# Kernel optimization log

Measured on AMD Instinct MI355X. Metric: run time of the kernel, lower is better.

Reference implementation:

```python
import math
import jax, jax.numpy as jnp
from jax import lax
import numpy as np

D_MODEL = 2048
BATCH = 4
SEQ = 4096
DEPTH = 4

GRID_W = 64
CTX_LEN = 256
N_MIXERS = 3
N_GA = len(range(0, DEPTH, N_MIXERS))
N_RT = len(range(1, DEPTH, N_MIXERS))
N_DF = len(range(2, DEPTH, N_MIXERS))

EPS = 1e-6
NEG_INF = -1e30
ROPE_THETA = 10000.0
BLOCK = 128

GA_HD = 128
GA_HEADS = D_MODEL // GA_HD
GA_KV = GA_HEADS // 4
GA_GROUP = GA_HEADS // GA_KV
WINDOW = 128

RT_HEADS = 8
RT_QK = D_MODEL // RT_HEADS
RT_V = 2 * RT_QK
CHUNK = 128

DF_HD = 128
DF_HEADS = D_MODEL // (2 * DF_HD)

D_FF = 256 * math.ceil(8 * D_MODEL / (3 * 256))
CONV_W = 3


def rms_norm(x, g):
    xf = x.astype(jnp.float32)
    y = xf * lax.rsqrt(jnp.mean(xf * xf, -1, keepdims=True) + EPS)
    return (y * g.astype(jnp.float32)).astype(x.dtype)


def head_group_norm(o, g):
    mu = jnp.mean(o, -1, keepdims=True)
    d = o - mu
    var = jnp.mean(d * d, -1, keepdims=True)
    return d * lax.rsqrt(var + EPS) * g.astype(jnp.float32).reshape(o.shape[2:])


def modulate(h, shift, scale):
    return h * (1 + scale) + shift


def adaln(cond, w, b):
    m = jax.nn.silu(cond) @ w + b
    return jnp.split(m, 6, -1)


def rope(x, cos, sin):
    half = x.shape[-1] // 2
    xf = x.astype(jnp.float32)
    x1, x2 = xf[..., :half], xf[..., half:]
    return jnp.concatenate([x1 * cos - x2 * sin, x1 * sin + x2 * cos], -1).astype(x.dtype)


def axial_rope_tables(rows_count, head_dim):
    rows = jnp.repeat(jnp.arange(rows_count), GRID_W).astype(jnp.float32)
    cols = jnp.tile(jnp.arange(GRID_W), rows_count).astype(jnp.float32)
    n_freq = head_dim // 4
    inv = ROPE_THETA ** (-jnp.arange(n_freq, dtype=jnp.float32) / n_freq)
    ang = jnp.concatenate([rows[:, None] * inv, cols[:, None] * inv], -1)
    return jnp.cos(ang), jnp.sin(ang)


def linear_rope_tables(n_tokens, head_dim):
    half = head_dim // 2
    inv = ROPE_THETA ** (-jnp.arange(half, dtype=jnp.float32) / half)
    ang = jnp.arange(n_tokens, dtype=jnp.float32)[:, None] * inv
    return jnp.cos(ang), jnp.sin(ang)


def joint_softmax(parts, sink=None):
    m = parts[0].max(-1, keepdims=True)
    for p in parts[1:]:
        m = jnp.maximum(m, p.max(-1, keepdims=True))
    if sink is not None:
        m = jnp.maximum(m, sink)
    es = [jnp.exp(p - m) for p in parts]
    den = sum(e.sum(-1, keepdims=True) for e in es)
    if sink is not None:
        den = den + jnp.exp(sink - m)
    return [e / den for e in es]


def windowed_gqa_mixer(h_lat, h_ctx, wqkv, sink, qk_g, wo, cos, sin, need_ctx):
    B, S, _ = h_lat.shape
    G = GA_GROUP
    scale = GA_HD ** -0.5

    def project(h):
        n = h.shape[1]
        q, k, v = jnp.split(h @ wqkv, [GA_HEADS * GA_HD, (GA_HEADS + GA_KV) * GA_HD], -1)
        q = rms_norm(q.reshape(B, n, GA_KV, G, GA_HD), qk_g[0]) * scale
        k = rms_norm(k.reshape(B, n, GA_KV, GA_HD), qk_g[1])
        return q, k, v.reshape(B, n, GA_KV, GA_HD)

    qc, kc, vc = project(h_ctx)
    ql, kl, vl = project(h_lat)
    ql = rope(ql, cos[:, None, None], sin[:, None, None])
    kl = rope(kl, cos[:, None], sin[:, None])
    sink_b = sink.astype(jnp.float32).reshape(GA_KV, G)[:, :, None, None]

    nb = S // BLOCK
    qb = ql.reshape(B, nb, BLOCK, GA_KV, G, GA_HD)

    def band(t):
        tp = jnp.pad(t, ((0, 0), (BLOCK, BLOCK), (0, 0), (0, 0))).reshape(B, nb + 2, BLOCK, *t.shape[2:])
        return jnp.concatenate([tp[:, :-2], tp[:, 1:-1], tp[:, 2:]], axis=2)

    kw, vw = band(kl), band(vl)
    qpos = jnp.arange(S).reshape(nb, BLOCK)[:, :, None]
    kpos = (jnp.arange(nb)[:, None] * BLOCK - BLOCK + jnp.arange(3 * BLOCK)[None, :])[:, None, :]
    mask = (jnp.abs(kpos - qpos) <= WINDOW) & (kpos >= 0) & (kpos < S)
    s_loc = jnp.einsum("bcingd,bcjnd->bcngij", qb, kw).astype(jnp.float32)
    s_loc = jnp.where(mask[None, :, None, None], s_loc, NEG_INF)
    s_ctx = jnp.einsum("bcingd,bjnd->bcngij", qb, kc).astype(jnp.float32)
    p_loc, p_ctx = joint_softmax([s_loc, s_ctx], sink_b)
    o = (jnp.einsum("bcngij,bcjnd->bcingd", p_loc.astype(vw.dtype), vw)
         + jnp.einsum("bcngij,bjnd->bcingd", p_ctx.astype(vc.dtype), vc))
    y_lat = o.reshape(B, S, GA_HEADS * GA_HD) @ wo

    y_ctx = None
    if need_ctx:
        s = jnp.einsum("bingd,bjnd->bngij", qc, kc).astype(jnp.float32)
        (p,) = joint_softmax([s], sink_b)
        oc = jnp.einsum("bngij,bjnd->bingd", p.astype(vc.dtype), vc)
        y_ctx = oc.reshape(B, h_ctx.shape[1], GA_HEADS * GA_HD) @ wo
    return y_lat, y_ctx


def retention_scan(q, k, v, log_gamma, state0):
    B, N, H, dk = q.shape
    dv = v.shape[-1]
    nc = N // CHUNK
    pos = jnp.arange(CHUNK, dtype=jnp.float32)
    rel = pos[:, None] - pos[None, :]
    lg = log_gamma.astype(jnp.float32)
    decay_mask = jnp.where(rel >= 0, jnp.exp(lg[:, None, None] * jnp.maximum(rel, 0.0)), 0.0)
    q_decay = jnp.exp(lg[:, None] * (pos + 1))[:, :, None]
    k_decay = jnp.exp(lg[:, None] * (CHUNK - 1 - pos))[:, :, None]
    chunk_decay = jnp.exp(lg * CHUNK)[:, None, None]

    def to_chunks(t):
        return t.reshape(B, nc, CHUNK, H, t.shape[-1]).transpose(1, 0, 3, 2, 4)

    def step(state, inp):
        qi, ki, vi = inp
        inner = jnp.einsum("bhid,bhjd->bhij", qi, ki) * decay_mask
        o = (jnp.einsum("bhij,bhje->bhie", inner, vi)
             + jnp.einsum("bhid,bhde->bhie", qi, state) * q_decay)
        state = state * chunk_decay + jnp.einsum("bhjd,bhje->bhde", ki * k_decay, vi)
        return state, o

    state, o = lax.scan(step, state0, (to_chunks(q), to_chunks(k), to_chunks(v)))
    return o.transpose(1, 0, 3, 2, 4).reshape(B, N, H, dv), state


def retention_mixer(h_lat, h_ctx, w_in, decay_logit, gn_g, wo, cos, sin, need_ctx):
    B, S, _ = h_lat.shape
    QK, V = RT_HEADS * RT_QK, RT_HEADS * RT_V

    def project(h):
        n = h.shape[1]
        q, k, v, gf, gb = jnp.split(h @ w_in, [QK, 2 * QK, 2 * QK + V, 2 * QK + 2 * V], -1)
        q = q.reshape(B, n, RT_HEADS, RT_QK) * (RT_QK ** -0.5)
        return q, k.reshape(B, n, RT_HEADS, RT_QK), v.reshape(B, n, RT_HEADS, RT_V), gf, gb

    log_gamma = jax.nn.log_sigmoid(decay_logit.astype(jnp.float32))
    qc, kc, vc, gfc, gbc = project(h_ctx)
    ql, kl, vl, gfl, gbl = project(h_lat)
    ql = rope(ql, cos[:, None], sin[:, None])
    kl = rope(kl, cos[:, None], sin[:, None])
    flip = lambda t: jnp.flip(t, 1)
    zero = jnp.zeros((B, RT_HEADS, RT_QK, RT_V), jnp.float32)

    oc_f, st_f = retention_scan(qc, kc, vc, log_gamma[0], zero)
    oc_b, st_b = retention_scan(flip(qc), flip(kc), flip(vc), log_gamma[1], zero)
    ol_f, _ = retention_scan(ql, kl, vl, log_gamma[0], st_f)
    ol_b, _ = retention_scan(flip(ql), flip(kl), flip(vl), log_gamma[1], st_b)

    def combine(of, ob, gf, gb):
        n = of.shape[1]
        yf = head_group_norm(of, gn_g[0]).reshape(B, n, V).astype(gf.dtype)
        yb = head_group_norm(ob, gn_g[1]).reshape(B, n, V).astype(gb.dtype)
        return (jax.nn.silu(gf) * yf + jax.nn.silu(gb) * yb) @ wo

    y_lat = combine(ol_f, flip(ol_b), gfl, gbl)
    y_ctx = combine(oc_f, flip(oc_b), gfc, gbc) if need_ctx else None
    return y_lat, y_ctx


def diff_attention_mixer(h_lat, h_ctx, wqkv, lam, qk_g, subln_g, wo, cos, sin, lambda_init, need_ctx):
    B, S, _ = h_lat.shape
    scale = DF_HD ** -0.5

    def project(h):
        n = h.shape[1]
        q, k, v = jnp.split(h @ wqkv, [2 * DF_HEADS * DF_HD, 4 * DF_HEADS * DF_HD], -1)
        q = rms_norm(q.reshape(B, n, DF_HEADS, 2, DF_HD), qk_g[0]) * scale
        k = rms_norm(k.reshape(B, n, DF_HEADS, 2, DF_HD), qk_g[1])
        return q, k, v.reshape(B, n, DF_HEADS, 2 * DF_HD)

    lam_f = lam.astype(jnp.float32)
    lmbda = jnp.exp(jnp.sum(lam_f[0] * lam_f[1])) - jnp.exp(jnp.sum(lam_f[2] * lam_f[3])) + lambda_init

    def attend(q, k_parts, v_parts):
        s = [jnp.einsum("bihrd,bjhrd->bhrij", q, kp).astype(jnp.float32) for kp in k_parts]
        probs = joint_softmax(s)
        return sum(jnp.einsum("bhij,bjhe->bihe", (p[:, :, 0] - lmbda * p[:, :, 1]).astype(vp.dtype), vp)
                   for p, vp in zip(probs, v_parts))

    def finish(o):
        o = rms_norm(o, subln_g) * (1.0 - lambda_init)
        return o.reshape(B, o.shape[1], DF_HEADS * 2 * DF_HD) @ wo

    qc, kc, vc = project(h_ctx)
    ql, kl, vl = project(h_lat)
    ql = rope(ql, cos[:, None, None], sin[:, None, None])
    kl = rope(kl, cos[:, None, None], sin[:, None, None])

    nb = S // BLOCK
    qb = ql.reshape(B, nb, BLOCK, DF_HEADS, 2, DF_HD).transpose(1, 0, 2, 3, 4, 5)
    o = lax.map(lambda qblk: attend(qblk, [kl, kc], [vl, vc]), qb)
    y_lat = finish(o.transpose(1, 0, 2, 3, 4).reshape(B, S, DF_HEADS, 2 * DF_HD))
    y_ctx = finish(attend(qc, [kc], [vc])) if need_ctx else None
    return y_lat, y_ctx


def conv_ffn(h, w_in, conv_w, conv_b, w_out):
    u = h @ w_in
    n = u.shape[1]
    pad = CONV_W // 2
    up = jnp.pad(u, ((0, 0), (pad, pad), (0, 0)))
    u = conv_b + sum(up[:, t:t + n] * conv_w[t] for t in range(CONV_W))
    a, b = jnp.split(u, 2, -1)
    return (jax.nn.silu(a) * b) @ w_out


def setup_inputs(seed: int = 0) -> dict:
    key = jax.random.key(seed)
    ks = iter(jax.random.split(key, 32))
    f32 = jnp.float32
    D = D_MODEL

    def nrm(shape, s):
        return jax.random.normal(next(ks), shape, f32) * s

    gamma0 = 1.0 - 2.0 ** (-5.0 - np.arange(RT_HEADS))
    decay_init = jnp.asarray(np.log(gamma0 / (1.0 - gamma0)), f32)
    ga_q = GA_HEADS * GA_HD
    return {
        "x": nrm((BATCH, SEQ, D), 1.0),
        "c": nrm((BATCH, D), 1.0),
        "ctx": nrm((BATCH, CTX_LEN, D), 1.0),
        "c_ctx": nrm((D,), 1.0),
        "mod_w": nrm((DEPTH, D, 6 * D), 0.5 * D ** -0.5),
        "mod_b": nrm((DEPTH, 6 * D), 0.02),
        "norm_g": 1.0 + nrm((DEPTH, 2, D), 0.02),
        "ffn_w_in": nrm((DEPTH, D, 2 * D_FF), D ** -0.5),
        "ffn_conv_w": nrm((DEPTH, CONV_W, 2 * D_FF), CONV_W ** -0.5),
        "ffn_conv_b": nrm((DEPTH, 2 * D_FF), 0.02),
# ... rest of the reference not shown
```

## Files before the change

### kernel.hip

```cpp
#include <hip/hip_runtime.h>
#include <hip/hip_bf16.h>
#include <cstdio>
#include <cstdint>
namespace pg8 {
#define PG8_LAS __attribute__((address_space(3)))
typedef unsigned short bf16_t;
typedef short bf16x8 __attribute__((ext_vector_type(8)));
typedef float f32x4 __attribute__((ext_vector_type(4)));
typedef unsigned u32x4 __attribute__((ext_vector_type(4)));
__device__ __forceinline__ int tid_of(int wave) { int t = (wave << 6) | (int)__builtin_amdgcn_mbcnt_hi(~0u, __builtin_amdgcn_mbcnt_lo(~0u, 0u)); asm volatile("" : "+v"(t)); return t; }
constexpr int BM = 256, BK = 64, HALF = 128, HTB = HALF * BK * 2  , STAGE_BYTES = 8 * HTB, NXCD = 8, WGM = 4;

__host__ __device__ __forceinline__ int lds_byte(int r, int c) { const int st = (r >> 4) * 2 + (c >> 5), rr = r & 15, cc = c & 31, ob = rr * 64 + cc * 2; return st * 1024 + (ob ^ (((ob >> 9) & 1) << 5)); }
__host__ __device__ __forceinline__ void stage_rc(int b, int& R, int& C) { const int st = b / 1024, sb = b % 1024, swz = sb ^ (((sb >> 9) & 1) << 5); R = (st >> 1) * 16 + swz / 64; C = (st & 1) * 32 + (swz % 64) / 2; }
__host__ __device__ __forceinline__ int perm32(int rho) { const int n = rho >> 4, i = rho & 15; return 8 * (i >> 2) + 4 * n + (i & 3); }

struct Unit { int pm, pn, k0, nt, aux; };
struct Gemm { const bf16_t* A; const bf16_t* Bt; int M, N, K; };
struct StaticOrder {
    int nM, nN, nwg, G, c, lat_only, ntk, split;
    __host__ __device__ void init(int nM_, int N, int K, int G_, int c_, int lat_only_, int split_) { nM = nM_; nN = N / BM; nwg = nM * nN; G = G_; c = c_; lat_only = lat_only_; ntk = K / BK; split = split_; }
    __host__ __device__ int kslice(int ks) const { return 2 * ((ks * (ntk / 2)) / 8); }
    __host__ __device__ bool next(int i, Unit& u) const {
        const long L = (long)i * G + c;
// ... 420 lines not shown

__device__ __forceinline__ void xcd_barrier(const XcdBarrier& b) {
    asm volatile("s_waitcnt vmcnt(0)" ::: "memory");
    __syncthreads();
    if (pg8::tid_of(b.wv) == 0) {
        unsigned* bar = b.bar;
        __builtin_amdgcn_s_waitcnt(0);
        unsigned nloc = b.st[0], nx = b.st[1];
        if (nloc == 0u) { xcd_barrier_complete(bar, b.x, nloc, nx); b.st[0] = nloc; b.st[1] = nx; }
        const unsigned old = xb_add(&bar[XB_XSUB(b.x)], 1u);
        const unsigned gen = old / nloc;
        if (old + 1u == (gen + 1u) * nloc) {
            __builtin_amdgcn_fence(__ATOMIC_RELEASE, "agent");
            asm volatile("s_waitcnt vmcnt(0)" ::: "memory");
            const unsigned og = xb_add(&bar[XB_TOP], 1u);
            const unsigned tg = og / nx;
            if (og + 1u == (tg + 1u) * nx) xb_add(&bar[XB_TOPGEN], 1u);
            else XB_SPIN(xb_ld(&bar[XB_TOPGEN]) == tg, bar);
            __builtin_amdgcn_fence(__ATOMIC_ACQUIRE, "agent");
            xb_add(&bar[XB_XGEN(b.x)], 1u);
            asm volatile("s_waitcnt vmcnt(0)" ::: "memory");
        } else {
            XB_SPIN(xb_ld(&bar[XB_XGEN(b.x)]) == gen, bar);
            __builtin_amdgcn_fence(__ATOMIC_ACQUIRE, "agent");
            asm volatile("s_waitcnt vmcnt(0)" ::: "memory");
        }
    }
    __syncthreads();
}
constexpr int NWAVES = 8, NTHR = 512;
constexpr int DM = 2048, NB = 4, SEQ = 4096, CTXL = 256, RPB = SEQ + CTXL  , MROWS = NB * RPB  ;
constexpr int DFF = 5632, DFF2 = 2 * DFF, DEPTH = 4, MODW = 6 * DM  ;
constexpr int GA_N = 3072, RT_N = 16384, DF_N = 6144, RT_V = 4096;
constexpr float EPS = 1e-6f;
constexpr size_t MiB = 1u << 20;
constexpr size_t WS_CTL = 0, CTL_ZERO_BYTES = 1 * MiB;
constexpr size_t WS_MOD = 16 * MiB;
constexpr size_t WS_W_FFN_IN = 17 * MiB;
constexpr size_t WS_W_FFN_OUT = 193 * MiB;
constexpr size_t WS_W_GA_QKV = 281 * MiB;
constexpr size_t WS_W_GA_WO = 305 * MiB;
constexpr size_t WS_W_RT_IN = 321 * MiB;
constexpr size_t WS_W_RT_WO = 385 * MiB;
constexpr size_t WS_W_DF_QKV = 401 * MiB;
constexpr size_t WS_W_DF_WO = 425 * MiB;
constexpr size_t WS_H = 433 * MiB;
constexpr size_t WS_ABUF = 569 * MiB;
constexpr size_t WS_PROJ = 637 * MiB;
constexpr size_t WS_OBUF = 1181 * MiB;
constexpr size_t WS_XBUF = 1368 * MiB, WS_MODP = WS_XBUF;
constexpr size_t WS_ROPE = 1504 * MiB;
constexpr size_t WS_ROPE_RT = 1506 * MiB;
constexpr size_t WS_END = 1510 * MiB;
constexpr int PART_G = 256, PART_GEMM = 208;
constexpr int CW_DQ_NEXT = 64, CW_DQ_DONE = 128;
constexpr unsigned DQ_STOP_AT = 17;
constexpr int MOD_KS = 32;
constexpr int CW_BAR = 4096;
constexpr int RING_BYTES = 131072, MISC_OFF = RING_BYTES + 320, LDS_BYTES = 147456;
struct Frame {
    LAS unsigned char* lds;
    volatile LAS unsigned* MISC;
    gu32* ctl;
    int tid, lane, wave, G, bid, gw, NGW;
};
struct Args { const float* in[24]; float* out; unsigned char* ws; int ph_lo, ph_hi; };

struct TrDesc { const float* W; bf16* WT; int K, N, item, abpair, qkcols, hd; };
__device__ __forceinline__ void tr_load(f32x4 (&wv)[8], const TrDesc& d, int lane) {
    const int nblk = d.N / 32, kb = d.item / nblk, nb = d.item % nblk, k0 = 64 * kb, n0 = 32 * nb;
    const int r8 = lane >> 3, c4 = (lane & 7) * 4;
#pragma unroll
    for (int i = 0; i < 8; ++i) wv[i] = __builtin_nontemporal_load((const GAS f32x4*)(d.W + (size_t)(k0 + 8 * i + r8) * d.N + n0 + c4));
}
__device__ __forceinline__ void tr_finish(const f32x4 (&wv)[8], const TrDesc& d, LAS float* scr, int lane) {
    const int nblk = d.N / 32, kb = d.item / nblk, nb = d.item % nblk, k0 = 64 * kb, n0 = 32 * nb;
    { const int r8 = lane >> 3, c4 = (lane & 7) * 4;
#pragma unroll
      for (int i = 0; i < 8; ++i) { LAS float* q = scr + (8 * i + r8) * 33 + c4; q[0] = wv[i].x; q[1] = wv[i].y; q[2] = wv[i].z; q[3] = wv[i].w; } }
    LDS_WAIT(); asm volatile("" ::: "memory");
    const int c = lane & 7;
#pragma unroll
    for (int j = 0; j < 4; ++j) { const int n = (lane >> 3) + 8 * j; const LAS float* s = scr + (8 * c) * 33 + n;
        v4u o; o.x = pk2(s[0 * 33], s[1 * 33]); o.y = pk2(s[2 * 33], s[3 * 33]); o.z = pk2(s[4 * 33], s[5 * 33]); o.w = pk2(s[6 * 33], s[7 * 33]);
        int drow = n0 + n; if (drow < d.qkcols) { const int dd = drow & (d.hd - 1), hh = d.hd >> 1; drow = (drow & ~(d.hd - 1)) + (dd < hh ? 2 * dd : 2 * (dd - hh) + 1); }
        if (d.abpair) { const int cc = drow < 5632 ? drow : drow - 5632; drow = (cc >> 7) * 256 + (cc & 127) + (drow < 5632 ? 0 : 128); }
        __builtin_nontemporal_store(o, (GAS v4u*)(d.WT + (size_t)drow * d.K + k0 + 8 * c)); }
    LDS_WAIT(); asm volatile("" ::: "memory");
}
constexpr int WI_FI = (DM / 64) * (DFF2 / 32), WI_FO = (DFF / 64) * (DM / 32), WI_GQ = (DM / 64) * (GA_N / 32), WI_GO = (DM / 64) * (DM / 32),
              WI_RI = (DM / 64) * (RT_N / 32), WI_RO = (RT_V / 64) * (DM / 32), WI_DQ = (DM / 64) * (DF_N / 32), WI_DO = (DM / 64) * (DM / 32);
constexpr int W_EARLY = WI_GQ + WI_GO, W_NITEMS = 4 * WI_FI + 4 * WI_FO + 2 * WI_GQ + 2 * WI_GO + WI_RI + WI_RO + WI_DQ + WI_DO;
__device__ __forceinline__ TrDesc p0_weight_desc(const Args& a, int r) {
    unsigned char* ws = a.ws;
    if (r < WI_GQ) return TrDesc{a.in[11], (bf16*)(ws + WS_W_GA_QKV), DM, GA_N, r, 0, 2560, 128}; r -= WI_GQ;
    if (r < WI_GO) return TrDesc{a.in[14], (bf16*)(ws + WS_W_GA_WO), DM, DM, r, 0, 0, 128}; r -= WI_GO;
    if (r < 4 * WI_FI) { const int l = r / WI_FI; return TrDesc{a.in[7] + (size_t)l * DM * DFF2, (bf16*)(ws + WS_W_FFN_IN) + (size_t)l * DFF2 * DM, DM, DFF2, r % WI_FI, 1, 0, 128}; } r -= 4 * WI_FI;
    if (r < 4 * WI_FO) { const int l = r / WI_FO; return TrDesc{a.in[10] + (size_t)l * DFF * DM, (bf16*)(ws + WS_W_FFN_OUT) + (size_t)l * DM * DFF, DFF, DM, r % WI_FO, 0, 0, 128}; } r -= 4 * WI_FO;
    if (r < WI_RI) return TrDesc{a.in[15], (bf16*)(ws + WS_W_RT_IN), DM, RT_N, r, 0, 4096, 256}; r -= WI_RI;
    if (r < WI_RO) return TrDesc{a.in[18], (bf16*)(ws + WS_W_RT_WO), RT_V, DM, r, 0, 0, 128}; r -= WI_RO;
    if (r < WI_DQ) return TrDesc{a.in[19], (bf16*)(ws + WS_W_DF_QKV), DM, DF_N, r, 0, 4096, 128}; r -= WI_DQ;
    if (r < WI_DO) return TrDesc{a.in[23], (bf16*)(ws + WS_W_DF_WO), DM, DM, r, 0, 0, 128}; r -= WI_DO;
    if (r < WI_GQ) return TrDesc{a.in[11] + (size_t)DM * GA_N, (bf16*)(ws + WS_W_GA_QKV) + (size_t)GA_N * DM, DM, GA_N, r, 0, 2560, 128}; r -= WI_GQ;
    return TrDesc{a.in[14] + (size_t)DM * DM, (bf16*)(ws + WS_W_GA_WO) + (size_t)DM * DM, DM, DM, r, 0, 0, 128};
}
__device__ __forceinline__ void p0_weight_item(const Args& a, LAS float* scr, int r, int lane) { const TrDesc d = p0_weight_desc(a, r); f32x4 wv[8]; tr_load(wv, d, lane); tr_finish(wv, d, scr, lane); }
__device__ __forceinline__ void dq_work(Frame& F0, const Args& a, bool until_gemm) {
    Frame F = F0; F.tid = opaque_tid(F0.wave); F.lane = F.tid & 63;
    if (F.G != PART_G) return;
    LAS float* scr = (LAS float*)(F.lds + F.wave * 16384);
    unsigned* ctl = (unsigned*)F.ctl;
    constexpr unsigned NDEF = (unsigned)(W_NITEMS - W_EARLY);
    if (!until_gemm) {
        unsigned r0 = 0u; if (F.lane == 0) r0 = xb_ld(&ctl[CW_DQ_NEXT]); r0 = (unsigned)__builtin_amdgcn_readfirstlane((int)r0);
        for (unsigned it = r0 + (unsigned)F.gw; it < NDEF; it += (unsigned)F.NGW) p0_weight_item(a, scr, W_EARLY + (int)it, F.lane);
        return;
    }
    static_assert(NDEF % 2u == 0u, "pairs");
    unsigned pa = 0u, pb = 0u; if (F.lane == 0) { pa = xb_add(&ctl[CW_DQ_NEXT], 2u); pb = xb_add(&ctl[CW_DQ_NEXT], 2u); }
    pa = (unsigned)__builtin_amdgcn_readfirstlane((int)pa); pb = (unsigned)__builtin_amdgcn_readfirstlane((int)pb);
    unsigned seen = 0u;
    f32x4 wvA[8], wvB[8]; TrDesc dA, dB;
    if (pa < NDEF) { dA = p0_weight_desc(a, W_EARLY + (int)pa); dB = p0_weight_desc(a, W_EARLY + (int)pa + 1); tr_load(wvA, dA, F.lane); tr_load(wvB, dB, F.lane); }
    while (pa < NDEF) {
        const bool stop = until_gemm && seen >= DQ_STOP_AT;
        unsigned nn = NDEF, dn = 0u;
        if (!stop && pb < NDEF && F.lane == 0) { nn = xb_add(&ctl[CW_DQ_NEXT], 2u); if (until_gemm) dn = xb_ld(&ctl[CW_DQ_DONE]); }
        tr_finish(wvA, dA, scr, F.lane);
        if (pb < NDEF) { dA = p0_weight_desc(a, W_EARLY + (int)pb); tr_load(wvA, dA, F.lane); }
        tr_finish(wvB, dB, scr, F.lane);
        if (pb < NDEF) { dB = p0_weight_desc(a, W_EARLY + (int)pb + 1); tr_load(wvB, dB, F.lane); }
        pa = pb; pb = (unsigned)__builtin_amdgcn_readfirstlane((int)nn); seen = (unsigned)__builtin_amdgcn_readfirstlane((int)dn);
    }
}
__device__ __forceinline__ void p0_prologue(Frame& F0, const Args& a) {
    Frame F = F0; F.tid = opaque_tid(F0.wave); F.lane = F.tid & 63;
    unsigned char* ws = a.ws;
    {
        LAS float* tab = (LAS float*)F.lds;
        for (int i = F.tid; i < 2048 * 5; i += NTHR) { const int v = i / 2048, k = i % 2048; const float x = (v < 4) ? a.in[1][v * 2048 + k] : a.in[3][k]; tab[k * 8 + v] = silu_f(x); }
        __syncthreads();
        float* modp = (float*)(ws + WS_MODP);
        for (int it = F.gw; it < DEPTH * 48 * MOD_KS; it += F.NGW) {
            const int l = it / (48 * MOD_KS), r = it % (48 * MOD_KS), nb = r / MOD_KS, ks = r % MOD_KS;
            const float* W = a.in[4] + ((size_t)l * 2048 + ks * (2048 / MOD_KS)) * MODW + nb * 256 + 4 * F.lane;
            f32x4 acc[5];
#pragma unroll
            for (int v = 0; v < 5; ++v) acc[v] = (f32x4){0.f, 0.f, 0.f, 0.f};
#pragma unroll 8
            for (int kk = 0; kk < 2048 / MOD_KS; ++kk) {
                const f32x4 w = *(const GAS f32x4*)(W + (size_t)kk * MODW);
                const LAS float* t = tab + (ks * (2048 / MOD_KS) + kk) * 8;
                const f32x4 s4 = *(const LAS f32x4*)t; const float s5 = t[4];
                acc[0] += w * s4[0]; acc[1] += w * s4[1]; acc[2] += w * s4[2]; acc[3] += w * s4[3]; acc[4] += w * s5;
            }
#pragma unroll
            for (int v = 0; v < 5; ++v) *(GAS f32x4*)(modp + ((size_t)(l * MOD_KS + ks) * 5 + v) * MODW + nb * 256 + 4 * F.lane) = acc[v];
        }
        __syncthreads();
    }
    {
        LAS float* scr = (LAS float*)(F.lds + F.wave * 16384);
        const int nit = (F.G == PART_G) ? W_EARLY : W_NITEMS;
        for (int it = F.gw; it < nit; it += F.NGW) p0_weight_item(a, scr, it, F.lane);
    }
    {
        float* tab = (float*)(ws + WS_ROPE);
        for (int i = F.bid * NTHR + F.tid; i < SEQ * 64; i += F.G * NTHR) {
            const int t = i >> 6, p = i & 63;
            const float inv = exp2f(-(float)(p & 31) * 0.4152410118609203f);
            const float pos = (float)((p < 32) ? (t >> 6) : (t & 63));
            float sn, cs; sincos_cw(pos * inv, sn, cs);
            tab[(size_t)t * 128 + p] = cs; tab[(size_t)t * 128 + 64 + p] = sn;
        }
        float* tab2 = (float*)(ws + WS_ROPE_RT);
        for (int i = F.bid * NTHR + F.tid; i < SEQ * 128; i += F.G * NTHR) {
            const int t = i >> 7, p = i & 127;
            const float inv = exp2f(-(float)p * 0.10381025296523008f);
            float sn, cs; sincos_cw((float)t * inv, sn, cs);
            tab2[(size_t)t * 256 + p] = cs; tab2[(size_t)t * 256 + 128 + p] = sn;
        }
    }
}
__device__ __forceinline__ void p0b_modfinal(Frame& F0, const Args& a) {
    Frame F = F0; F.tid = opaque_tid(F0.wave); F.lane = F.tid & 63;
    const float* modp = (const float*)(a.ws + WS_MODP); float* mod = (float*)(a.ws + WS_MOD);
// ... 192 lines not shown
  for (int r = 1; r < 16; ++r) pmax = fmaxf(pmax, p0[r]);
#pragma unroll
  for (int r = 0; r < 16; ++r) pmax = fmaxf(pmax, p1[r]);
  { auto rr = __builtin_amdgcn_permlane32_swap(__float_as_uint(pmax), __float_as_uint(pmax), false, false);
    pmax = fmaxf(__uint_as_float(rr[0]), __uint_as_float(rr[1])); }
  if (__builtin_expect(__all(pmax - m_reg <= THR), 1)) { mn = m_reg; alpha = 1.f; }
  else { mn = fmaxf(m_reg, pmax); alpha = __builtin_amdgcn_exp2f((m_reg - mn) * C); m_reg = mn; }
  const float mnC = -mn * C;
#pragma unroll
  for (int r = 0; r < 16; ++r) p0[r] = fmaf(p0[r], C, mnC);
#pragma unroll
  for (int r = 0; r < 16; ++r) p1[r] = fmaf(p1[r], C, mnC);
#pragma unroll
  for (int r = 0; r < 16; ++r) p0[r] = __builtin_amdgcn_exp2f(p0[r]);
}
__device__ __forceinline__ void finishSM(f32x16& p0, f32x16& p1, float alpha, float& l_reg, bf16x8& pa0, bf16x8& pa1, bf16x8& pa2, bf16x8& pa3) {
#pragma unroll
  for (int r = 0; r < 16; ++r) p1[r] = __builtin_amdgcn_exp2f(p1[r]);
  float ps = 0;
#pragma unroll
  for (int r = 0; r < 16; ++r) ps += p0[r];
#pragma unroll
  for (int r = 0; r < 16; ++r) ps += p1[r];
  { auto rr = __builtin_amdgcn_permlane32_swap(__float_as_uint(ps), __float_as_uint(ps), false, false);
    ps = __uint_as_float(rr[0]) + __uint_as_float(rr[1]); }
  l_reg = l_reg * alpha + ps;
#define PK4(P, BASE, OUT) do { unsigned a0 = cvtpk(P[BASE + 0], P[BASE + 1]), a1 = cvtpk(P[BASE + 2], P[BASE + 3]);   \
    unsigned b0 = cvtpk(P[BASE + 4], P[BASE + 5]), b1 = cvtpk(P[BASE + 6], P[BASE + 7]);                              \
    auto r0 = __builtin_amdgcn_permlane32_swap(a0, b0, false, false); auto r1 = __builtin_amdgcn_permlane32_swap(a1, b1, false, false); \
    v4u w = {r0[0], r1[0], r0[1], r1[1]}; OUT = *reinterpret_cast<bf16x8*>(&w); } while (0)
  PK4(p0, 0, pa0); PK4(p0, 8, pa1); PK4(p1, 0, pa2); PK4(p1, 8, pa3);
#undef PK4
}
__device__ __forceinline__ void qkt(f32x16& p0, f32x16& p1, const char* Ks, const bf16x8* qr, int r32, int hi) {
  p0 = f32x16{}; p1 = f32x16{};
#pragma unroll
  for (int d0 = 0; d0 < 8; ++d0) { const int cb = (d0 * 16 + hi * 8) * 2;
    bf16x8 b0 = *reinterpret_cast<const bf16x8*>(Ks + KSWZ(r32, cb));
    bf16x8 b1 = *reinterpret_cast<const bf16x8*>(Ks + KSWZ(32 + r32, cb));
    p0 = __builtin_amdgcn_mfma_f32_32x32x16_bf16(b0, qr[d0], p0, 0, 0, 0);
    p1 = __builtin_amdgcn_mfma_f32_32x32x16_bf16(b1, qr[d0], p1, 0, 0, 0); }
}
__device__ __forceinline__ int v_st(int k, int c) { const int kk = (k & ~0xC) | ((k & 4) << 1) | ((k & 8) >> 1); return ((kk >> 3) * 4 + (c >> 5)) * 512 + ((kk & 7) * 32 + (c & 31)) * 2; }
__device__ __forceinline__ int v_rd_base(int lane) { return ((lane & 3) << 3) | (((lane >> 2) & 3) << 6) | (((lane >> 4) & 1) << 5) | (((lane >> 5) & 1) << 8); }
constexpr int v_rd_off(int d0, int ks, int half) { return d0 * 512 + ks * 4096 + half * 2048; }
template <int OFF> __device__ __forceinline__ s16x4 tr_read(int vb) {
  s16x4 r; asm volatile("ds_read_b64_tr_b16 %0, %1 offset:%2" : "=&v"(r) : "v"(vb), "i"(OFF) : "memory"); return r;
}
template <int D0> __device__ __forceinline__ void pv_one(f32x16& od, int vb, bf16x8 pa0, bf16x8 pa1, bf16x8 pa2, bf16x8 pa3) {
  const s16x4 l0 = tr_read<v_rd_off(D0, 0, 0)>(vb), h0 = tr_read<v_rd_off(D0, 0, 1)>(vb), l1 = tr_read<v_rd_off(D0, 1, 0)>(vb), h1 = tr_read<v_rd_off(D0, 1, 1)>(vb);
  const s16x4 l2 = tr_read<v_rd_off(D0, 2, 0)>(vb), h2 = tr_read<v_rd_off(D0, 2, 1)>(vb), l3 = tr_read<v_rd_off(D0, 3, 0)>(vb), h3 = tr_read<v_rd_off(D0, 3, 1)>(vb);
  asm volatile("s_waitcnt lgkmcnt(0)" ::: "memory"); SBAR();
#define PK(L, H) (bf16x8){L[0], L[1], L[2], L[3], H[0], H[1], H[2], H[3]}
  od = __builtin_amdgcn_mfma_f32_32x32x16_bf16(PK(l0, h0), pa0, od, 0, 0, 0);
  od = __builtin_amdgcn_mfma_f32_32x32x16_bf16(PK(l1, h1), pa1, od, 0, 0, 0);
  od = __builtin_amdgcn_mfma_f32_32x32x16_bf16(PK(l2, h2), pa2, od, 0, 0, 0);
  od = __builtin_amdgcn_mfma_f32_32x32x16_bf16(PK(l3, h3), pa3, od, 0, 0, 0);
#undef PK
}
constexpr size_t SHM2_K = 16384, SHM2_V = 32768, SHM_ATTN2 = 2 * SHM2_K + 2 * SHM2_V + NWAVES * 64 * 4;
template <int LDQ, int LDK, int LDO>
__device__ __forceinline__ void attn2_body(const bf16* __restrict__ Qb, const bf16* __restrict__ Kh, const bf16* __restrict__ Vh, bf16* __restrict__ Ob, int NT, char* lds, int wave) {
  const int tid = pg8::tid_of(wave); const int wid = __builtin_amdgcn_readfirstlane(tid >> 6), lane = tid & 63, r32 = lane & 31, hi = lane >> 5;
  char* K_lds = lds; char* V_lds = lds + 2 * SHM2_K;
  LAS unsigned char* ldsl = (LAS unsigned char*)(uintptr_t)(unsigned)(uintptr_t)lds;
  float m_reg = -1e30f, l_reg = 0.f; f32x16 o[8] = {}; bf16x8 qr[8];
  const bf16* Qw = Qb + (long)(wid * QBLK + r32) * LDQ + hi * 8;
#pragma unroll
  for (int d0 = 0; d0 < 8; ++d0) qr[d0] = *reinterpret_cast<const bf16x8*>(Qw + d0 * 16);
  const int koff = (tid >> 4) * LDK + (((tid & 15) ^ ((tid >> 4) & 7)) * 8);
  int voff; { const int kk0 = 8 * (tid >> 7) + ((tid >> 2) & 7), k0 = (kk0 & ~0xC) | ((kk0 & 4) << 1) | ((kk0 & 8) >> 1); voff = k0 * LDK + 32 * ((tid >> 5) & 3) + 8 * (tid & 3); }
  const int vb0 = (int)(uintptr_t)V_lds + v_rd_base(lane);
#define A2_STAGE(j_, b_) do { const bf16* kp = Kh + (long)(j_) * 64 * LDK + koff; const bf16* vp = Vh + (long)(j_) * 64 * LDK + voff; \
    _Pragma("unroll") for (int i = 0; i < 2; ++i) __builtin_amdgcn_global_load_lds((const unsigned*)(kp + (long)i * 32 * LDK), (LAS unsigned*)(ldsl + (b_) * SHM2_K + wid * 1024 + i * 8192), 16, 0, 0); \
    _Pragma("unroll") for (int i = 0; i < 4; ++i) __builtin_amdgcn_global_load_lds((const unsigned*)(vp + (long)(i & 1) * 32 * LDK + (i >> 1) * 128), (LAS unsigned*)(ldsl + 2 * SHM2_K + (b_) * SHM2_V + wid * 1024 + i * 8192), 16, 0, 0); } while (0)
  A2_STAGE(0, 0);
  f32x16 p0, p1; float mn, al; bf16x8 pa0, pa1, pa2, pa3;
  for (int j = 0; j < NT; ++j) {
    const int b = j & 1;
    asm volatile("s_waitcnt vmcnt(0) lgkmcnt(0)\n\ts_barrier" ::: "memory");
    if (j + 1 < NT) A2_STAGE(j + 1, b ^ 1);
    qkt(p0, p1, K_lds + b * SHM2_K, qr, r32, hi);
    partialSM(p0, p1, m_reg, mn, al, false, 0, 0, hi);
    finishSM(p0, p1, al, l_reg, pa0, pa1, pa2, pa3);
    if (__any(al < 1.f)) {
#pragma unroll
      for (int d = 0; d < 8; ++d)
#pragma unroll
        for (int r = 0; r < 16; ++r) o[d][r] *= al; }
    const int vb = vb0 + b * (int)SHM2_V;
    pv_one<0>(o[0], vb, pa0, pa1, pa2, pa3); pv_one<1>(o[1], vb, pa0, pa1, pa2, pa3); pv_one<2>(o[2], vb, pa0, pa1, pa2, pa3); pv_one<3>(o[3], vb, pa0, pa1, pa2, pa3);
    pv_one<0>(o[4], vb + 16384, pa0, pa1, pa2, pa3); pv_one<1>(o[5], vb + 16384, pa0, pa1, pa2, pa3); pv_one<2>(o[6], vb + 16384, pa0, pa1, pa2, pa3); pv_one<3>(o[7], vb + 16384, pa0, pa1, pa2, pa3);
  }
  { const float rl = __builtin_amdgcn_rcpf(l_reg);
    bf16* Ow = Ob + (long)(wid * QBLK + r32) * LDO;
#pragma unroll
    for (int d0 = 0; d0 < 8; ++d0)
#pragma unroll
      for (int g = 0; g < 4; g += 2) {
        const unsigned a0 = pk2(o[d0][4 * g + 0] * rl, o[d0][4 * g + 1] * rl), a1 = pk2(o[d0][4 * g + 2] * rl, o[d0][4 * g + 3] * rl);
        const unsigned b0 = pk2(o[d0][4 * g + 4] * rl, o[d0][4 * g + 5] * rl), b1 = pk2(o[d0][4 * g + 6] * rl, o[d0][4 * g + 7] * rl);
        auto s0 = __builtin_amdgcn_permlane32_swap(a0, b0, false, false); auto s1 = __builtin_amdgcn_permlane32_swap(a1, b1, false, false);
        v4u w = {s0[0], s1[0], s0[1], s1[1]};
        *(v4u*)(Ow + d0 * 32 + 8 * (g + hi)) = w; } }
  asm volatile("s_waitcnt vmcnt(0) lgkmcnt(0)\n\ts_barrier" ::: "memory");
#undef A2_STAGE
}

template <int LDQ, int LDK, int LDO, bool BAND, bool SINK>
__device__ __forceinline__ void attn3_body(const bf16* __restrict__ Qb, const bf16* __restrict__ Kh, const bf16* __restrict__ Vh, bf16* __restrict__ Ob,
                                           int NT, int nctx, int latrow0, int klat0, int q0, float sink, char* lds, int wave) {
  const int tid = pg8::tid_of(wave); const int wid = __builtin_amdgcn_readfirstlane(tid >> 6), lane = tid & 63, r32 = lane & 31, hi = lane >> 5;
  char* K_lds = lds; char* V_lds = lds + 2 * SHM2_K;
  LAS unsigned char* ldsl = (LAS unsigned char*)(uintptr_t)(unsigned)(uintptr_t)lds;
  float m_reg = SINK ? sink : -1e30f, l_reg = SINK ? 1.f : 0.f; f32x16 o[4] = {}; bf16x8 qr[8];
  const bf16* Qw = Qb + (long)(wid * QBLK + r32) * LDQ + hi * 8;
#pragma unroll
  for (int d0 = 0; d0 < 8; ++d0) qr[d0] = *reinterpret_cast<const bf16x8*>(Qw + d0 * 16);
  const int qidx = q0 + wid * QBLK + r32, qlo = q0 + wid * QBLK;
  const int koff = (tid >> 4) * LDK + (((tid & 15) ^ ((tid >> 4) & 7)) * 8);
  int voff; { const int kk0 = 8 * (tid >> 7) + ((tid >> 2) & 7), k0 = (kk0 & ~0xC) | ((kk0 & 4) << 1) | ((kk0 & 8) >> 1); voff = k0 * LDK + 32 * ((tid >> 5) & 3) + 8 * (tid & 3); }
  const int vb0 = (int)(uintptr_t)V_lds + v_rd_base(lane);
#define A3_ROW(j_) ((j_) < nctx ? 64 * (j_) : latrow0 + 64 * ((j_) - nctx))
#define A3_STAGE(j_, b_) do { const long r0_ = A3_ROW(j_); const bf16* kp = Kh + r0_ * LDK + koff; const bf16* vp = Vh + r0_ * LDK + voff; \
    _Pragma("unroll") for (int i = 0; i < 2; ++i) __builtin_amdgcn_global_load_lds((const unsigned*)(kp + (long)i * 32 * LDK), (LAS unsigned*)(ldsl + (b_) * SHM2_K + wid * 1024 + i * 8192), 16, 0, 0); \
    _Pragma("unroll") for (int i = 0; i < 2; ++i) __builtin_amdgcn_global_load_lds((const unsigned*)(vp + (long)i * 32 * LDK), (LAS unsigned*)(ldsl + 2 * SHM2_K + (b_) * SHM2_V + wid * 1024 + i * 8192), 16, 0, 0); } while (0)
  A3_STAGE(0, 0);
  f32x16 p0, p1; float mn, al; bf16x8 pa0, pa1, pa2, pa3;
  for (int j = 0; j < NT; ++j) {
    const int b = j & 1;
    asm volatile("s_waitcnt vmcnt(0) lgkmcnt(0)\n\ts_barrier" ::: "memory");
    if (j + 1 < NT) A3_STAGE(j + 1, b ^ 1);
    const bool band = BAND && j >= nctx; const int kq = klat0 + 64 * (j - nctx);
    if (!band || (kq + 63 >= qlo - 128 && kq <= qlo + QBLK - 1 + 128)) {
      qkt(p0, p1, K_lds + b * SHM2_K, qr, r32, hi);
      partialSM(p0, p1, m_reg, mn, al, band, kq, qidx, hi);
      finishSM(p0, p1, al, l_reg, pa0, pa1, pa2, pa3);
      if (__any(al < 1.f)) {
#pragma unroll
        for (int d = 0; d < 4; ++d)
#pragma unroll
          for (int r = 0; r < 16; ++r) o[d][r] *= al; }
      const int vb = vb0 + b * (int)SHM2_V;
      pv_one<0>(o[0], vb, pa0, pa1, pa2, pa3); pv_one<1>(o[1], vb, pa0, pa1, pa2, pa3); pv_one<2>(o[2], vb, pa0, pa1, pa2, pa3); pv_one<3>(o[3], vb, pa0, pa1, pa2, pa3);
    }
  }
  { const float rl = __builtin_amdgcn_rcpf(l_reg);
    bf16* Ow = Ob + (long)(wid * QBLK + r32) * LDO;
#pragma unroll
    for (int d0 = 0; d0 < 4; ++d0)
#pragma unroll
      for (int g = 0; g < 4; g += 2) {
        const unsigned a0 = pk2(o[d0][4 * g + 0] * rl, o[d0][4 * g + 1] * rl), a1 = pk2(o[d0][4 * g + 2] * rl, o[d0][4 * g + 3] * rl);
        const unsigned b0 = pk2(o[d0][4 * g + 4] * rl, o[d0][4 * g + 5] * rl), b1 = pk2(o[d0][4 * g + 6] * rl, o[d0][4 * g + 7] * rl);
        auto s0 = __builtin_amdgcn_permlane32_swap(a0, b0, false, false); auto s1 = __builtin_amdgcn_permlane32_swap(a1, b1, false, false);
        v4u w = {s0[0], s1[0], s0[1], s1[1]};
        *(v4u*)(Ow + d0 * 32 + 8 * (g + hi)) = w; } }
  asm volatile("s_waitcnt vmcnt(0) lgkmcnt(0)\n\ts_barrier" ::: "memory");
#undef A3_STAGE
#undef A3_ROW
}
}
__device__ __forceinline__ void ga_attn_phase(Frame& F0, const Args& a, int jg, int need_ctx, char* lds) {
    Frame F = F0; F.tid = opaque_tid(F0.wave); F.lane = F.tid & 63;
    const bf16* proj = (const bf16*)(a.ws + WS_PROJ); bf16* ob = (bf16*)(a.ws + WS_OBUF);
    const float* sinkp = a.in[12] + jg * 16;
    const int nlat = NB * 16 * 16, nunits = nlat + (need_ctx ? NB * 16 : 0);
    for (int u = F.bid; u < nunits; u += F.G) {
        int head, b, qrow, nt, latrow0, klat0, q0;
        if (u < nlat) { const int w = u & 255, x = w & 7, i = w >> 3; head = (x >> 1) * 4 + (i & 3); const int qt = (x & 1) * 8 + (i >> 2); b = u >> 8;
            const int ks = (qt * 256 - 128 < 0) ? 0 : qt * 256 - 128, ke = (qt * 256 + 384 > SEQ) ? SEQ : qt * 256 + 384;
            qrow = CTXL + qt * 256; nt = 4 + (ke - ks) / 64; latrow0 = CTXL + ks; klat0 = ks; q0 = qt * 256; }
        else { const int uu = u - nlat; head = uu & 15; b = uu >> 4; qrow = 0; nt = 4; latrow0 = 0; klat0 = 0; q0 = 0; }
        const int kv = head >> 2; const size_t rb = (size_t)b * RPB;
        att::attn3_body<GA_N, GA_N, DM, true, true>(proj + (rb + qrow) * GA_N + head * 128, proj + rb * GA_N + 2048 + kv * 128, proj + rb * GA_N + 2560 + kv * 128,
            ob + (rb + qrow) * DM + head * 128, nt, 4, latrow0, klat0, q0, sinkp[head], lds, F.wave);
    }
}
__device__ __forceinline__ void df_attn_phase(Frame& F0, const Args& a, char* lds) {
    Frame F = F0; F.tid = opaque_tid(F0.wave); F.lane = F.tid & 63;
    const bf16* proj = (const bf16*)(a.ws + WS_PROJ); bf16* ob = (bf16*)(a.ws + WS_OBUF);
    const int nlat = NB * 16 * 16, nunits = nlat + NB * 16;
    for (int u = F.bid; u < nunits; u += F.G) {
        int qt, combo, b, nt; size_t qrow;
        if (u < nlat) { const int w = u & 255, i = w >> 3; qt = i >> 1; combo = (w & 7) * 2 + (i & 1); b = u >> 8; nt = RPB / 64; qrow = (size_t)b * RPB + CTXL + qt * 256; }
        else { const int uu = u - nlat; combo = uu & 15; b = uu >> 4; nt = CTXL / 64; qrow = (size_t)b * RPB; }
        const int hh = combo >> 1, r = combo & 1;
        const size_t rb = (size_t)b * RPB;
        att::attn2_body<DF_N, DF_N, 4096>(proj + qrow * DF_N + (hh * 2 + r) * 128, proj + rb * DF_N + 2048 + (hh * 2 + r) * 128, proj + rb * DF_N + 4096 + hh * 256,
            ob + qrow * 4096 + r * 2048 + hh * 256, nt, lds, F.wave);
    }
}
namespace rt {
__device__ __forceinline__ unsigned off_a(unsigned row, unsigned ch) { return 2048u * (row >> 3) + 512u * (ch >> 2) + 64u * (row & 7) + 16u * ((ch & 3) ^ ((row >> 2) & 3)); }
__device__ __forceinline__ unsigned rr_base(unsigned lane, unsigned e) { return off_a(lane & 31, 2 * e + (lane >> 5)); }
__device__ __forceinline__ unsigned tr_base(unsigned lane, unsigned t) {
    const unsigned h = lane >> 5, blk = (lane >> 4) & 1, q = (lane & 15) >> 2, p = lane & 3;
    return off_a(8 * h + 4 * t + q, 2 * blk + (p >> 1)) + 8 * (p & 1);
}
template <int OFF> __device__ __forceinline__ s16x4 trd(unsigned addr) { s16x4 r; asm volatile("ds_read_b64_tr_b16 %0, %1 offset:%2" : "=&v"(r) : "v"(addr), "i"(OFF) : "memory"); return r; }
template <int OFF> __device__ __forceinline__ bf16x8 rrd(unsigned addr) { bf16x8 r; asm volatile("ds_read_b128 %0, %1 offset:%2" : "=&v"(r) : "v"(addr), "i"(OFF) : "memory"); return r; }
__device__ __forceinline__ int crow(int r, int hi) { return (r & 3) + 8 * (r >> 2) + 4 * hi; }
#define PK8(L, H) (bf16x8){L[0], L[1], L[2], L[3], H[0], H[1], H[2], H[3]}
constexpr int RQ = 0, RK = 32768, RV = 65536, RS = 98304;
template <int SP> __device__ __forceinline__ void mm_rr(f32x16& c0, f32x16& c1, unsigned aE, unsigned aO, unsigned bE, unsigned bO) {
    const bf16x8 a0 = rrd<512 * SP>(aE), a1 = rrd<512 * SP>(aO);
    const bf16x8 b00 = rrd<512 * SP>(bE), b01 = rrd<512 * SP>(bO), b10 = rrd<512 * SP + 8192>(bE), b11 = rrd<512 * SP + 8192>(bO);
    asm volatile("s_waitcnt lgkmcnt(0)" ::: "memory"); SBAR();
    c0 = __builtin_amdgcn_mfma_f32_32x32x16_bf16(a0, b00, c0, 0, 0, 0); c1 = __builtin_amdgcn_mfma_f32_32x32x16_bf16(a0, b10, c1, 0, 0, 0);
    c0 = __builtin_amdgcn_mfma_f32_32x32x16_bf16(a1, b01, c0, 0, 0, 0); c1 = __builtin_amdgcn_mfma_f32_32x32x16_bf16(a1, b11, c1, 0, 0, 0);
// ... 261 lines not shown
```

Measured before the change: 8.998 ms.

## Split deferred weight-transpose queue into eight streams and transpose attention PV output layout

The single global atomic counter for deferred weight dequant/transpose items becomes eight per-bid counters. Each counter covers an interleaved stream of item pairs, which reduces atomic contention. The GEMM partition shrinks from 208 to 168 workgroups and the stop threshold rises, so more blocks do weight prep. The PV MFMA operand order is also swapped, so the output accumulator is transposed. The rescale and normalisation factors now go through LDS, and the output is written as scalar bf16 stores instead of packed permlane-swapped vector stores. That risks slower, uncoalesced writes and extra LDS round trips.

```diff
diff --git a/kernel.hip b/kernel.hip
--- a/kernel.hip
+++ b/kernel.hip
@@ -496,9 +496,9 @@
 constexpr size_t WS_ROPE = 1504 * MiB;
 constexpr size_t WS_ROPE_RT = 1506 * MiB;
 constexpr size_t WS_END = 1510 * MiB;
-constexpr int PART_G = 256, PART_GEMM = 208;
-constexpr int CW_DQ_NEXT = 64, CW_DQ_DONE = 128;
-constexpr unsigned DQ_STOP_AT = 17;
+constexpr int PART_G = 256, PART_GEMM = 168;
+constexpr int CW_DQ_NEXT = 64  , CW_DQ_DONE = 640;
+constexpr unsigned DQ_STOP_AT = 25;
 constexpr int MOD_KS = 32;
 constexpr int CW_BAR = 4096;
 constexpr int RING_BYTES = 131072, MISC_OFF = RING_BYTES + 320, LDS_BYTES = 147456;
@@ -554,28 +554,35 @@
     if (F.G != PART_G) return;
     LAS float* scr = (LAS float*)(F.lds + F.wave * 16384);
     unsigned* ctl = (unsigned*)F.ctl;
-    constexpr unsigned NDEF = (unsigned)(W_NITEMS - W_EARLY);
+    constexpr unsigned NDEF = (unsigned)(W_NITEMS - W_EARLY), KPS = NDEF / 16u;
+    static_assert(NDEF % 16u == 0u, "8 streams of pairs");
     if (!until_gemm) {
-        unsigned r0 = 0u; if (F.lane == 0) r0 = xb_ld(&ctl[CW_DQ_NEXT]); r0 = (unsigned)__builtin_amdgcn_readfirstlane((int)r0);
-        for (unsigned it = r0 + (unsigned)F.gw; it < NDEF; it += (unsigned)F.NGW) p0_weight_item(a, scr, W_EARLY + (int)it, F.lane);
+#pragma unroll 1
+        for (unsigned x = 0; x < 8u; ++x) {
+            unsigned r0 = 0u; if (F.lane == 0) r0 = xb_ld(&ctl[CW_DQ_NEXT + 64 * x]); r0 = (unsigned)__builtin_amdgcn_readfirstlane((int)r0);
+            for (unsigned k = r0 + (unsigned)F.gw; k < KPS; k += (unsigned)F.NGW) { const int it = W_EARLY + 2 * (int)(x + 8u * k);
+                p0_weight_item(a, scr, it, F.lane); p0_weight_item(a, scr, it + 1, F.lane); }
+        }
         return;
     }
-    static_assert(NDEF % 2u == 0u, "pairs");
-    unsigned pa = 0u, pb = 0u; if (F.lane == 0) { pa = xb_add(&ctl[CW_DQ_NEXT], 2u); pb = xb_add(&ctl[CW_DQ_NEXT], 2u); }
-    pa = (unsigned)__builtin_amdgcn_readfirstlane((int)pa); pb = (unsigned)__builtin_amdgcn_readfirstlane((int)pb);
+    unsigned* cnt = &ctl[CW_DQ_NEXT + 64 * (F.bid & 7)]; const int x = F.bid & 7;
+    unsigned ka = 0u, kb = 0u; if (F.lane == 0) { ka = xb_add(cnt, 1u); kb = xb_add(cnt, 1u); }
+    ka = (unsigned)__builtin_amdgcn_readfirstlane((int)ka); kb = (unsigned)__builtin_amdgcn_readfirstlane((int)kb);
     unsigned seen = 0u;
     f32x4 wvA[8], wvB[8]; TrDesc dA, dB;
-    if (pa < NDEF) { dA = p0_weight_desc(a, W_EARLY + (int)pa); dB = p0_weight_desc(a, W_EARLY + (int)pa + 1); tr_load(wvA, dA, F.lane); tr_load(wvB, dB, F.lane); }
-    while (pa < NDEF) {
-        const bool stop = until_gemm && seen >= DQ_STOP_AT;
-        unsigned nn = NDEF, dn = 0u;
-        if (!stop && pb < NDEF && F.lane == 0) { nn = xb_add(&ctl[CW_DQ_NEXT], 2u); if (until_gemm) dn = xb_ld(&ctl[CW_DQ_DONE]); }
+#define DQ_ITEM(k_) (W_EARLY + 2 * (x + 8 * (int)(k_)))
+    if (ka < KPS) { dA = p0_weight_desc(a, DQ_ITEM(ka)); dB = p0_weight_desc(a, DQ_ITEM(ka) + 1); tr_load(wvA, dA, F.lane); tr_load(wvB, dB, F.lane); }
+    while (ka < KPS) {
+        const bool stop = seen >= DQ_STOP_AT;
+        unsigned kn = KPS, dn = 0u;
+        if (!stop && kb < KPS && F.lane == 0) { kn = xb_add(cnt, 1u); dn = xb_ld(&ctl[CW_DQ_DONE]); }
         tr_finish(wvA, dA, scr, F.lane);
-        if (pb < NDEF) { dA = p0_weight_desc(a, W_EARLY + (int)pb); tr_load(wvA, dA, F.lane); }
+        if (kb < KPS) { dA = p0_weight_desc(a, DQ_ITEM(kb)); tr_load(wvA, dA, F.lane); }
         tr_finish(wvB, dB, scr, F.lane);
-        if (pb < NDEF) { dB = p0_weight_desc(a, W_EARLY + (int)pb + 1); tr_load(wvB, dB, F.lane); }
-        pa = pb; pb = (unsigned)__builtin_amdgcn_readfirstlane((int)nn); seen = (unsigned)__builtin_amdgcn_readfirstlane((int)dn);
-    }
+        if (kb < KPS) { dB = p0_weight_desc(a, DQ_ITEM(kb) + 1); tr_load(wvB, dB, F.lane); }
+        ka = kb; kb = (unsigned)__builtin_amdgcn_readfirstlane((int)kn); seen = (unsigned)__builtin_amdgcn_readfirstlane((int)dn);
+    }
+#undef DQ_ITEM
 }
 __device__ __forceinline__ void p0_prologue(Frame& F0, const Args& a) {
     Frame F = F0; F.tid = opaque_tid(F0.wave); F.lane = F.tid & 63;
@@ -874,10 +881,10 @@
   const s16x4 l2 = tr_read<v_rd_off(D0, 2, 0)>(vb), h2 = tr_read<v_rd_off(D0, 2, 1)>(vb), l3 = tr_read<v_rd_off(D0, 3, 0)>(vb), h3 = tr_read<v_rd_off(D0, 3, 1)>(vb);
   asm volatile("s_waitcnt lgkmcnt(0)" ::: "memory"); SBAR();
 #define PK(L, H) (bf16x8){L[0], L[1], L[2], L[3], H[0], H[1], H[2], H[3]}
-  od = __builtin_amdgcn_mfma_f32_32x32x16_bf16(PK(l0, h0), pa0, od, 0, 0, 0);
-  od = __builtin_amdgcn_mfma_f32_32x32x16_bf16(PK(l1, h1), pa1, od, 0, 0, 0);
-  od = __builtin_amdgcn_mfma_f32_32x32x16_bf16(PK(l2, h2), pa2, od, 0, 0, 0);
-  od = __builtin_amdgcn_mfma_f32_32x32x16_bf16(PK(l3, h3), pa3, od, 0, 0, 0);
+  od = __builtin_amdgcn_mfma_f32_32x32x16_bf16(pa0, PK(l0, h0), od, 0, 0, 0);
+  od = __builtin_amdgcn_mfma_f32_32x32x16_bf16(pa1, PK(l1, h1), od, 0, 0, 0);
+  od = __builtin_amdgcn_mfma_f32_32x32x16_bf16(pa2, PK(l2, h2), od, 0, 0, 0);
+  od = __builtin_amdgcn_mfma_f32_32x32x16_bf16(pa3, PK(l3, h3), od, 0, 0, 0);
 #undef PK
 }
 constexpr size_t SHM2_K = 16384, SHM2_V = 32768, SHM_ATTN2 = 2 * SHM2_K + 2 * SHM2_V + NWAVES * 64 * 4;
@@ -885,6 +892,7 @@
 __device__ __forceinline__ void attn2_body(const bf16* __restrict__ Qb, const bf16* __restrict__ Kh, const bf16* __restrict__ Vh, bf16* __restrict__ Ob, int NT, char* lds, int wave) {
   const int tid = pg8::tid_of(wave); const int wid = __builtin_amdgcn_readfirstlane(tid >> 6), lane = tid & 63, r32 = lane & 31, hi = lane >> 5;
   char* K_lds = lds; char* V_lds = lds + 2 * SHM2_K;
+  float* ws = (float*)(lds + 2 * SHM2_K + 2 * SHM2_V) + wid * 64; float* li_l = ws; float* al_l = ws + 32;
   LAS unsigned char* ldsl = (LAS unsigned char*)(uintptr_t)(unsigned)(uintptr_t)lds;
   float m_reg = -1e30f, l_reg = 0.f; f32x16 o[8] = {}; bf16x8 qr[8];
   const bf16* Qw = Qb + (long)(wid * QBLK + r32) * LDQ + hi * 8;
@@ -905,26 +913,24 @@
     qkt(p0, p1, K_lds + b * SHM2_K, qr, r32, hi);
     partialSM(p0, p1, m_reg, mn, al, false, 0, 0, hi);
     finishSM(p0, p1, al, l_reg, pa0, pa1, pa2, pa3);
-    if (__any(al < 1.f)) {
+    if (__any(al < 1.f)) { if (hi == 0) al_l[r32] = al; asm volatile("s_waitcnt lgkmcnt(0)" ::: "memory");
 #pragma unroll
       for (int d = 0; d < 8; ++d)
 #pragma unroll
-        for (int r = 0; r < 16; ++r) o[d][r] *= al; }
+        for (int r = 0; r < 16; ++r) o[d][r] *= al_l[crow(r, hi)]; }
     const int vb = vb0 + b * (int)SHM2_V;
     pv_one<0>(o[0], vb, pa0, pa1, pa2, pa3); pv_one<1>(o[1], vb, pa0, pa1, pa2, pa3); pv_one<2>(o[2], vb, pa0, pa1, pa2, pa3); pv_one<3>(o[3], vb, pa0, pa1, pa2, pa3);
     pv_one<0>(o[4], vb + 16384, pa0, pa1, pa2, pa3); pv_one<1>(o[5], vb + 16384, pa0, pa1, pa2, pa3); pv_one<2>(o[6], vb + 16384, pa0, pa1, pa2, pa3); pv_one<3>(o[7], vb + 16384, pa0, pa1, pa2, pa3);
   }
-  { const float rl = __builtin_amdgcn_rcpf(l_reg);
-    bf16* Ow = Ob + (long)(wid * QBLK + r32) * LDO;
-#pragma unroll
-    for (int d0 = 0; d0 < 8; ++d0)
-#pragma unroll
-      for (int g = 0; g < 4; g += 2) {
-        const unsigned a0 = pk2(o[d0][4 * g + 0] * rl, o[d0][4 * g + 1] * rl), a1 = pk2(o[d0][4 * g + 2] * rl, o[d0][4 * g + 3] * rl);
-        const unsigned b0 = pk2(o[d0][4 * g + 4] * rl, o[d0][4 * g + 5] * rl), b1 = pk2(o[d0][4 * g + 6] * rl, o[d0][4 * g + 7] * rl);
-        auto s0 = __builtin_amdgcn_permlane32_swap(a0, b0, false, false); auto s1 = __builtin_amdgcn_permlane32_swap(a1, b1, false, false);
-        v4u w = {s0[0], s1[0], s0[1], s1[1]};
-        *(v4u*)(Ow + d0 * 32 + 8 * (g + hi)) = w; } }
+  if (hi == 0) li_l[r32] = l_reg; asm volatile("s_waitcnt lgkmcnt(0)" ::: "memory");
+  float rli[16];
+#pragma unroll
+  for (int r = 0; r < 16; ++r) rli[r] = __builtin_amdgcn_rcpf(li_l[crow(r, hi)]);
+  bf16* Ow = Ob + (long)(wid * QBLK) * LDO;
+#pragma unroll
+  for (int r = 0; r < 16; ++r) { const int orow = crow(r, hi);
+#pragma unroll
+    for (int d0 = 0; d0 < 8; ++d0) Ow[(long)orow * LDO + d0 * 32 + r32] = (bf16)f2bf(o[d0][r] * rli[r]); }
   asm volatile("s_waitcnt vmcnt(0) lgkmcnt(0)\n\ts_barrier" ::: "memory");
 #undef A2_STAGE
 }
@@ -934,6 +940,7 @@
                                            int NT, int nctx, int latrow0, int klat0, int q0, float sink, char* lds, int wave) {
   const int tid = pg8::tid_of(wave); const int wid = __builtin_amdgcn_readfirstlane(tid >> 6), lane = tid & 63, r32 = lane & 31, hi = lane >> 5;
   char* K_lds = lds; char* V_lds = lds + 2 * SHM2_K;
+  float* ws = (float*)(lds + 2 * SHM2_K + 2 * SHM2_V) + wid * 64; float* li_l = ws; float* al_l = ws + 32;
   LAS unsigned char* ldsl = (LAS unsigned char*)(uintptr_t)(unsigned)(uintptr_t)lds;
   float m_reg = SINK ? sink : -1e30f, l_reg = SINK ? 1.f : 0.f; f32x16 o[4] = {}; bf16x8 qr[8];
   const bf16* Qw = Qb + (long)(wid * QBLK + r32) * LDQ + hi * 8;
@@ -958,26 +965,24 @@
       qkt(p0, p1, K_lds + b * SHM2_K, qr, r32, hi);
       partialSM(p0, p1, m_reg, mn, al, band, kq, qidx, hi);
       finishSM(p0, p1, al, l_reg, pa0, pa1, pa2, pa3);
-      if (__any(al < 1.f)) {
+      if (__any(al < 1.f)) { if (hi == 0) al_l[r32] = al; asm volatile("s_waitcnt lgkmcnt(0)" ::: "memory");
 #pragma unroll
         for (int d = 0; d < 4; ++d)
 #pragma unroll
-          for (int r = 0; r < 16; ++r) o[d][r] *= al; }
+          for (int r = 0; r < 16; ++r) o[d][r] *= al_l[crow(r, hi)]; }
       const int vb = vb0 + b * (int)SHM2_V;
       pv_one<0>(o[0], vb, pa0, pa1, pa2, pa3); pv_one<1>(o[1], vb, pa0, pa1, pa2, pa3); pv_one<2>(o[2], vb, pa0, pa1, pa2, pa3); pv_one<3>(o[3], vb, pa0, pa1, pa2, pa3);
     }
   }
-  { const float rl = __builtin_amdgcn_rcpf(l_reg);
-    bf16* Ow = Ob + (long)(wid * QBLK + r32) * LDO;
-#pragma unroll
-    for (int d0 = 0; d0 < 4; ++d0)
-#pragma unroll
-      for (int g = 0; g < 4; g += 2) {
-        const unsigned a0 = pk2(o[d0][4 * g + 0] * rl, o[d0][4 * g + 1] * rl), a1 = pk2(o[d0][4 * g + 2] * rl, o[d0][4 * g + 3] * rl);
-        const unsigned b0 = pk2(o[d0][4 * g + 4] * rl, o[d0][4 * g + 5] * rl), b1 = pk2(o[d0][4 * g + 6] * rl, o[d0][4 * g + 7] * rl);
-        auto s0 = __builtin_amdgcn_permlane32_swap(a0, b0, false, false); auto s1 = __builtin_amdgcn_permlane32_swap(a1, b1, false, false);
-        v4u w = {s0[0], s1[0], s0[1], s1[1]};
-        *(v4u*)(Ow + d0 * 32 + 8 * (g + hi)) = w; } }
+  if (hi == 0) li_l[r32] = l_reg; asm volatile("s_waitcnt lgkmcnt(0)" ::: "memory");
+  float rli[16];
+#pragma unroll
+  for (int r = 0; r < 16; ++r) rli[r] = __builtin_amdgcn_rcpf(li_l[crow(r, hi)]);
+  bf16* Ow = Ob + (long)(wid * QBLK) * LDO;
+#pragma unroll
+  for (int r = 0; r < 16; ++r) { const int orow = crow(r, hi);
+#pragma unroll
+    for (int d0 = 0; d0 < 4; ++d0) Ow[(long)orow * LDO + d0 * 32 + r32] = (bf16)f2bf(o[d0][r] * rli[r]); }
   asm volatile("s_waitcnt vmcnt(0) lgkmcnt(0)\n\ts_barrier" ::: "memory");
 #undef A3_STAGE
 #undef A3_ROW
```

After: 8.978 ms, median of 2. About the same (-0.2%).
